# Performance work log

Hardware: AMD Instinct MI355X
Metric: run time of the kernel (lower is better)

Reference implementation:

```python
import math
import jax
import jax.numpy as jnp
from jax import lax

D_MODEL = 1024
BATCH = 16
SEQ = 2048
DEPTH = 4

GRID_W = 64
CTX_LEN = 256
HEAD_DIM = 64
DN_HEADS = 4
DN_WIDTH = DN_HEADS * HEAD_DIM
DN_CHUNK = 64
CONV_W = 5
SWA_HEADS = 8
SWA_KV_HEADS = 2
SWA_GROUP = SWA_HEADS // SWA_KV_HEADS
SWA_WIDTH = SWA_HEADS * HEAD_DIM
SWA_KV_WIDTH = SWA_KV_HEADS * HEAD_DIM
WINDOW = 128
SWA_BLOCK = 128
ROPE_BASE = 10000.0
HG_HEADS = 4
HG_WIDTH = HG_HEADS * HEAD_DIM
HG_CHUNK = 64
D_MIX = DN_WIDTH + SWA_WIDTH + HG_WIDTH
D_FF = 4 * D_MODEL
N_MOD = 6
EPS = 1e-6
F32 = jnp.float32
IN_SIZES = (3 * DN_WIDTH, DN_WIDTH, 2 * DN_HEADS, 2 * DN_HEADS,
            SWA_WIDTH, SWA_KV_WIDTH, SWA_KV_WIDTH,
            HG_WIDTH, 2 * HG_WIDTH, HG_WIDTH, HG_WIDTH)
D_IN = 4 * DN_WIDTH + 4 * DN_HEADS + SWA_WIDTH + 2 * SWA_KV_WIDTH + 5 * HG_WIDTH


def rmsnorm(x, gain):
    xf = x.astype(F32)
    y = xf * lax.rsqrt(jnp.mean(xf * xf, axis=-1, keepdims=True) + EPS)
    return (y * gain.astype(F32)).astype(x.dtype)


def modulate(h, shift, scale):
    return h * (1 + scale) + shift


def to_heads(a, n):
    B, T, _ = a.shape
    return a.reshape(B, T, n, -1).transpose(0, 2, 1, 3)


def from_heads(a):
    B, H, T, d = a.shape
    return a.transpose(0, 2, 1, 3).reshape(B, T, H * d)


def l2norm(a):
    a = a.astype(F32)
    return a * lax.rsqrt(jnp.sum(a * a, axis=-1, keepdims=True) + EPS)


def head_norm_gate(o, gain, gate):
    o = o * lax.rsqrt(jnp.mean(o * o, axis=-1, keepdims=True) + EPS) * gain.astype(F32)
    return (from_heads(o) * jax.nn.silu(gate.astype(F32))).astype(gate.dtype)


def centred_conv(a, w):
    pad = CONV_W // 2
    return lax.conv_general_dilated(a, w[:, None, :], (1,), [(pad, pad)],
                                    dimension_numbers=('NWC', 'WIO', 'NWC'),
                                    feature_group_count=a.shape[-1])


def split_in(p):
    out, start = [], 0
    for size in IN_SIZES:
        out.append(p[..., start:start + size])
        start += size
    return out


def flip_t(a, d):
    return jnp.flip(a, axis=2) if d else a


def to_chunks(a, C):
    B, H, T = a.shape[:3]
    return jnp.moveaxis(a.reshape((B, H, T // C, C) + a.shape[3:]), 2, 0)


def from_chunks(a):
    a = jnp.moveaxis(a, 0, 2)
    return a.reshape(a.shape[:2] + (-1,) + a.shape[4:])


def axial_rope_tables(T):
    rows = T // GRID_W
    row = jnp.repeat(jnp.arange(rows), GRID_W).astype(F32)
    col = jnp.tile(jnp.arange(GRID_W), rows).astype(F32)
    half = HEAD_DIM // 2
    inv = ROPE_BASE ** (-jnp.arange(0, half, 2, dtype=F32) / half)
    ang = jnp.concatenate([row[:, None] * inv, col[:, None] * inv], axis=-1)
    return jnp.cos(ang), jnp.sin(ang)


def apply_rope(a, cos, sin):
    a1, a2 = a[..., :HEAD_DIM // 2], a[..., HEAD_DIM // 2:]
    return jnp.concatenate([a1 * cos - a2 * sin, a1 * sin + a2 * cos], axis=-1)


def gated_delta_scan(q, k, v, beta, g, S0):
    C = DN_CHUNK
    tri = jnp.tril(jnp.ones((C, C), bool))
    strict = jnp.tril(jnp.ones((C, C), bool), -1)
    eye = jnp.eye(C, dtype=F32)

    def step(S, blk):
        qi, ki, vi, bi, gi = blk
        gc = jnp.cumsum(gi, axis=-1)
        decay = jnp.exp(jnp.where(tri, gc[..., :, None] - gc[..., None, :], -jnp.inf))
        kb = ki * bi[..., None]
        a = jnp.where(strict, jnp.einsum('bhid,bhjd->bhij', kb, ki) * decay, 0.0) + eye
        rhs = jnp.concatenate([vi * bi[..., None], kb * jnp.exp(gc)[..., None]], axis=-1)
        uw = lax.linalg.triangular_solve(a, rhs, left_side=True, lower=True, unit_diagonal=True)
        u, w = uw[..., :HEAD_DIM], uw[..., HEAD_DIM:]
        v_new = u - jnp.einsum('bhck,bhkv->bhcv', w, S)
        scores = jnp.einsum('bhid,bhjd->bhij', qi, ki) * decay
        o = (jnp.einsum('bhck,bhkv->bhcv', qi * jnp.exp(gc)[..., None], S)
             + jnp.einsum('bhij,bhjv->bhiv', scores, v_new))
        g_last = gc[..., -1:]
        S = (S * jnp.exp(g_last)[..., None]
             + jnp.einsum('bhck,bhcv->bhkv', ki * jnp.exp(g_last - gc)[..., None], v_new))
        return S, o

    S, o = lax.scan(step, S0, tuple(to_chunks(t, C) for t in (q, k, v, beta, g)))
    return from_chunks(o), S


def gla_scan(q, k, v, logf, S0):
    C = HG_CHUNK
    tri = jnp.tril(jnp.ones((C, C), bool))[:, :, None]

    def step(S, blk):
        qi, ki, vi, lfi = blk
        bc = jnp.cumsum(lfi, axis=2)
        decay = jnp.exp(jnp.where(tri, bc[:, :, :, None, :] - bc[:, :, None, :, :], -jnp.inf))
        scores = jnp.einsum('bhik,bhijk,bhjk->bhij', qi, decay, ki)
        o = (jnp.einsum('bhij,bhjv->bhiv', scores, vi)
             + jnp.einsum('bhck,bhkv->bhcv', qi * jnp.exp(bc), S))
        b_last = bc[:, :, -1:, :]
        S = (S * jnp.exp(b_last)[:, :, 0, :, None]
             + jnp.einsum('bhck,bhcv->bhkv', ki * jnp.exp(b_last - bc), vi))
        return S, o

    S, o = lax.scan(step, S0, tuple(to_chunks(t, C) for t in (q, k, v, logf)))
    return from_chunks(o), S


def deltanet_group(p_lat, p_ctx, conv_w, A_log, dt_bias, norm_g, need_ctx):
    def prep(qkv, a, b):
        qkv = jax.nn.silu(centred_conv(qkv, conv_w))
        q, k, v = jnp.split(qkv, 3, axis=-1)
        q = l2norm(to_heads(q, DN_HEADS)) * HEAD_DIM ** -0.5
        k = l2norm(to_heads(k, DN_HEADS))
        v = to_heads(v, DN_HEADS).astype(F32)
        B, T, _ = a.shape
        a = a.reshape(B, T, 2, DN_HEADS).astype(F32)
        g = -jnp.exp(A_log.astype(F32)) * jax.nn.softplus(a + dt_bias.astype(F32))
        beta = jax.nn.sigmoid(b.reshape(B, T, 2, DN_HEADS).astype(F32))
        return q, k, v, g.transpose(2, 0, 3, 1), beta.transpose(2, 0, 3, 1)

    qkv_l, gate_l, a_l, b_l = p_lat
    qkv_c, gate_c, a_c, b_c = p_ctx
    ql, kl, vl, gl, bl = prep(qkv_l, a_l, b_l)
    qc, kc, vc, gc, bc = prep(qkv_c, a_c, b_c)
    B, H = ql.shape[:2]
    o_l = jnp.zeros_like(vl)
    o_c = jnp.zeros_like(vc)
    for d in range(2):
        S0 = jnp.zeros((B, H, HEAD_DIM, HEAD_DIM), F32)
        oc, S_ctx = gated_delta_scan(flip_t(qc, d), flip_t(kc, d), flip_t(vc, d),
                                     flip_t(bc[d], d), flip_t(gc[d], d), S0)
        ol, _ = gated_delta_scan(flip_t(ql, d), flip_t(kl, d), flip_t(vl, d),
                                 flip_t(bl[d], d), flip_t(gl[d], d), S_ctx)
        o_l = o_l + flip_t(ol, d)
        o_c = o_c + flip_t(oc, d)
    y_l = head_norm_gate(o_l, norm_g, gate_l)
    y_c = head_norm_gate(o_c, norm_g, gate_c) if need_ctx else None
    return y_l, y_c


def swa_group(q_l, k_l, v_l, q_c, k_c, v_c, sink, cos, sin, need_ctx):
    B, T, _ = q_l.shape
    L = k_c.shape[1]
    nb, Bk = T // SWA_BLOCK, SWA_BLOCK
    scale = HEAD_DIM ** -0.5
    ql = apply_rope(to_heads(q_l, SWA_HEADS).astype(F32), cos, sin) * scale
    kl = apply_rope(to_heads(k_l, SWA_KV_HEADS).astype(F32), cos, sin)
    vl = to_heads(v_l, SWA_KV_HEADS).astype(F32)
    kc = to_heads(k_c, SWA_KV_HEADS).astype(F32)
    vc = to_heads(v_c, SWA_KV_HEADS).astype(F32)
    sink = sink.astype(F32).reshape(SWA_KV_HEADS, SWA_GROUP)
    qb = ql.reshape(B, SWA_KV_HEADS, SWA_GROUP, nb, Bk, HEAD_DIM)

    def band(a):
        ap = jnp.pad(a, ((0, 0), (0, 0), (Bk, Bk), (0, 0))).reshape(B, SWA_KV_HEADS, nb + 2, Bk, HEAD_DIM)
        return jnp.concatenate([ap[:, :, :-2], ap[:, :, 1:-1], ap[:, :, 2:]], axis=3)

    kb, vb = band(kl), band(vl)
    blk = jnp.arange(nb)[:, None]
    qpos = blk * Bk + jnp.arange(Bk)[None, :]
    kpos = (blk - 1) * Bk + jnp.arange(3 * Bk)[None, :]
    valid = ((jnp.abs(qpos[:, :, None] - kpos[:, None, :]) <= WINDOW)
             & (kpos[:, None, :] >= 0) & (kpos[:, None, :] < T))
    s_loc = jnp.where(valid, jnp.einsum('bhgnqd,bhnkd->bhgnqk', qb, kb), -jnp.inf)
    s_ctx = jnp.einsum('bhgnqd,bhld->bhgnql', qb, kc)
    s_sink = jnp.broadcast_to(sink[None, :, :, None, None, None], s_loc.shape[:-1] + (1,))
    p = jax.nn.softmax(jnp.concatenate([s_loc, s_ctx, s_sink], axis=-1), axis=-1)
    o = (jnp.einsum('bhgnqk,bhnkd->bhgnqd', p[..., :3 * Bk], vb)
         + jnp.einsum('bhgnql,bhld->bhgnqd', p[..., 3 * Bk:3 * Bk + L], vc))
    y_l = from_heads(o.reshape(B, SWA_HEADS, T, HEAD_DIM)).astype(q_l.dtype)
    y_c = None
    if need_ctx:
        qc = (to_heads(q_c, SWA_HEADS).astype(F32) * scale).reshape(B, SWA_KV_HEADS, SWA_GROUP, L, HEAD_DIM)
        s_cc = jnp.einsum('bhgld,bhmd->bhglm', qc, kc)
        s_sk = jnp.broadcast_to(sink[None, :, :, None, None], s_cc.shape[:-1] + (1,))
        pc = jax.nn.softmax(jnp.concatenate([s_cc, s_sk], axis=-1), axis=-1)
        oc = jnp.einsum('bhglm,bhmd->bhgld', pc[..., :L], vc)
        y_c = from_heads(oc.reshape(B, SWA_HEADS, L, HEAD_DIM)).astype(q_c.dtype)
    return y_l, y_c


def hgrn2_group(p_lat, p_ctx, lb, norm_g, need_ctx):
    lbh = lb.astype(F32).reshape(2, HG_HEADS, HEAD_DIM)

    def prep(q, f, i):
        B, T, _ = f.shape
        z = f.reshape(B, T, 2, HG_HEADS, HEAD_DIM).astype(F32)
        logf = jnp.logaddexp(jnp.log(lbh), jnp.log1p(-lbh) + jax.nn.log_sigmoid(z))
        k = (1 - lbh) * jax.nn.sigmoid(-z)
        perm = (2, 0, 3, 1, 4)
        return (to_heads(q, HG_HEADS).astype(F32), to_heads(i, HG_HEADS).astype(F32),
                k.transpose(perm), logf.transpose(perm))

    q_l, f_l, i_l, gate_l = p_lat
    q_c, f_c, i_c, gate_c = p_ctx
    ql, vl, kl, lfl = prep(q_l, f_l, i_l)
    qc, vc, kc, lfc = prep(q_c, f_c, i_c)
    B = ql.shape[0]
    o_l = jnp.zeros_like(vl)
    o_c = jnp.zeros_like(vc)
    for d in range(2):
        S0 = jnp.zeros((B, HG_HEADS, HEAD_DIM, HEAD_DIM), F32)
        oc, S_ctx = gla_scan(flip_t(qc, d), flip_t(kc[d], d), flip_t(vc, d), flip_t(lfc[d], d), S0)
        ol, _ = gla_scan(flip_t(ql, d), flip_t(kl[d], d), flip_t(vl, d), flip_t(lfl[d], d), S_ctx)
        o_l = o_l + flip_t(ol, d)
        o_c = o_c + flip_t(oc, d)
    y_l = head_norm_gate(o_l, norm_g, gate_l)
# ... rest of the reference not shown
```

## Files before the change

### kernel.hip

```cpp
#include <hip/hip_runtime.h>
#include <hip/hip_cooperative_groups.h>
#include <cstdio>
#include <cstdint>
namespace cg = cooperative_groups;

__device__ __forceinline__ int lane_id_fresh() { unsigned m = ~0u; asm volatile("" : "+s"(m)); return (int)__builtin_amdgcn_mbcnt_hi(m, __builtin_amdgcn_mbcnt_lo(m, 0u)); }
namespace pg8 {
#define PG8_LAS __attribute__((address_space(3)))
typedef unsigned short bf16_t;
typedef short bf16x8 __attribute__((ext_vector_type(8)));
typedef float f32x4 __attribute__((ext_vector_type(4)));
typedef unsigned u32x4 __attribute__((ext_vector_type(4)));
constexpr int BM = 256, BK = 64, HALF = 128, HTB = HALF * BK * 2  , STAGE_BYTES = 8 * HTB, NXCD = 8, WGM = 8;

__host__ __device__ __forceinline__ int lds_byte(int r, int c) { const int st = (r >> 4) * 2 + (c >> 5), rr = r & 15, cc = c & 31, ob = rr * 64 + cc * 2; return st * 1024 + (ob ^ (((ob >> 9) & 1) << 5)); }
__host__ __device__ __forceinline__ void stage_rc(int b, int& R, int& C) { const int st = b / 1024, sb = b % 1024, swz = sb ^ (((sb >> 9) & 1) << 5); R = (st >> 1) * 16 + swz / 64; C = (st & 1) * 32 + (swz % 64) / 2; }
__host__ __device__ __forceinline__ int perm32(int rho) { const int n = rho >> 4, i = rho & 15; return 8 * (i >> 2) + 4 * n + (i & 3); }

struct Unit { int pm, pn, ks; };
struct Gemm { const bf16_t* A; const bf16_t* Bt; int M, N, K, ldk; };

struct StaticOrder {
    int nM, nN, nwg, G, c;
    __host__ __device__ void init(int M, int N, int G_, int c_) { nM = M / BM; nN = N / BM; nwg = nM * nN; G = G_; c = c_; }
// ... 428 lines not shown
            for (int m = 0; m < 7; ++m) { const int pp = tg + 10 * m; if (pp < 64) { float a0 = 0.f, a1 = 0.f, a2 = 0.f, a3 = 0.f;
#pragma unroll
                for (int t = 0; t < 5; ++t) { const u32x2 raw = *(const LAS u32x2*)(RAW + (pp + t) * RST + c4 * 4);
                    a0 += bflo(raw[0]) * wc[t][0]; a1 += bfhi(raw[0]) * wc[t][1]; a2 += bflo(raw[1]) * wc[t][2]; a3 += bfhi(raw[1]) * wc[t][3]; }
                f32x4 o; o[0] = a0 / (1.f + __expf(-a0)); o[1] = a1 / (1.f + __expf(-a1)); o[2] = a2 / (1.f + __expf(-a2)); o[3] = a3 / (1.f + __expf(-a3));
                *(LAS f32x4*)(cdst + pp * SST) = o; } } }
        __syncthreads();
        { const int t = tid >> 3, part = tid & 7;
          const f32x4 q0 = *(const LAS f32x4*)(qs + t * SST + part * 8), q1 = *(const LAS f32x4*)(qs + t * SST + part * 8 + 4);
          const f32x4 k0 = *(const LAS f32x4*)(ks + t * SST + part * 8), k1 = *(const LAS f32x4*)(ks + t * SST + part * 8 + 4);
          const f32x4 v0 = *(const LAS f32x4*)(vs + t * SST + part * 8), v1 = *(const LAS f32x4*)(vs + t * SST + part * 8 + 4);
          float sq = (q0[0] * q0[0] + q0[1] * q0[1]) + (q0[2] * q0[2] + q0[3] * q0[3]) + (q1[0] * q1[0] + q1[1] * q1[1]) + (q1[2] * q1[2] + q1[3] * q1[3]);
          float sk = (k0[0] * k0[0] + k0[1] * k0[1]) + (k0[2] * k0[2] + k0[3] * k0[3]) + (k1[0] * k1[0] + k1[1] * k1[1]) + (k1[2] * k1[2] + k1[3] * k1[3]);
          sq = sum8(sq); sk = sum8(sk);
          const float rq = rsqrtf(sq + EPS) * 0.125f, rk = rsqrtf(sk + EPS);
          u32x4 qo, ko, vo;
          qo[0] = pk2(q0[0] * rq, q0[1] * rq); qo[1] = pk2(q0[2] * rq, q0[3] * rq); qo[2] = pk2(q1[0] * rq, q1[1] * rq); qo[3] = pk2(q1[2] * rq, q1[3] * rq);
          ko[0] = pk2(k0[0] * rk, k0[1] * rk); ko[1] = pk2(k0[2] * rk, k0[3] * rk); ko[2] = pk2(k1[0] * rk, k1[1] * rk); ko[3] = pk2(k1[2] * rk, k1[3] * rk);
          vo[0] = pk2(v0[0], v0[1]); vo[1] = pk2(v0[2], v0[3]); vo[2] = pk2(v1[0], v1[1]); vo[3] = pk2(v1[2], v1[3]);
          bf16_t* dst = QKV + ((size_t)(base + t) * 4 + h) * 192 + part * 8;
          *(u32x4*)dst = qo; *(u32x4*)(dst + 64) = ko; *(u32x4*)(dst + 128) = vo; }
        __syncthreads();
    }
    { bf16_t* Pw = (bf16_t*)(p.ws + WS_P); const float* rc = (const float*)(p.ws + WS_ROPE); const float* rs = rc + 2048 * 32;
      const int gt = blockIdx.x * NTHR + tid, GT = gridDim.x * NTHR;
      for (int idx = gt; idx < BATCH * SEQ * 8; idx += GT) { const int rl = idx >> 3, rem = idx & 7, kh = rem >> 2, g = rem & 3;
          const int bb = rl >> 11, t = rl & 2047;
          bf16_t* pp = Pw + (size_t)(bb * TPB + CTX + t) * NP + PC_SK + kh * 64 + g * 8;
          const u32x4 r1 = *(const u32x4*)pp, r2 = *(const u32x4*)(pp + 32);
          const f32x4 c0 = *(const f32x4*)(rc + t * 32 + g * 8), c1 = *(const f32x4*)(rc + t * 32 + g * 8 + 4), s0 = *(const f32x4*)(rs + t * 32 + g * 8), s1 = *(const f32x4*)(rs + t * 32 + g * 8 + 4);
          u32x4 o1, o2;
#pragma unroll
          for (int e = 0; e < 4; ++e) { const float xa = bflo(r1[e]), xb = bfhi(r1[e]), ya = bflo(r2[e]), yb = bfhi(r2[e]);
              const float ca = e < 2 ? c0[2 * e] : c1[2 * e - 4], cb = e < 2 ? c0[2 * e + 1] : c1[2 * e - 3], sa = e < 2 ? s0[2 * e] : s1[2 * e - 4], sb = e < 2 ? s0[2 * e + 1] : s1[2 * e - 3];
              o1[e] = pk2(xa * ca - ya * sa, xb * cb - yb * sb); o2[e] = pk2(xa * sa + ya * ca, xb * sb + yb * cb); }
          *(u32x4*)pp = o1; *(u32x4*)(pp + 32) = o2; } }
}

__device__ __forceinline__ void dn_seq(const Params& p, int l, int s, LAS unsigned char* lds, const int wvs) {
    const int tid = wvs * 64 + lane_id_fresh(); const int lane = tid & 63;
    const int b = s >> 3, h = (s >> 1) & 3, d = s & 1;
    LAS bf16_t* QH = (LAS bf16_t*)lds; LAS bf16_t* KH = QH + 64 * HST; LAS bf16_t* VB = KH + 64 * HST; LAS bf16_t* KTT = VB + 64 * HST; LAS bf16_t* LM = KTT + 64 * HST; LAS bf16_t* SCM = LM + 64 * HST; LAS bf16_t* OB = SCM + 64 * HST;
    LAS float* LF = (LAS float*)(OB + 64 * HST);
    LAS bf16_t* DI = (LAS bf16_t*)(LF + 4 * 16 * 17);
    LAS float* GC = (LAS float*)(DI + 4 * 16 * 24); LAS float* EG = GC + 64; LAS float* BETA = EG + 64; LAS float* GL = BETA + 64;
    const bf16_t* QKV = (const bf16_t*)(p.ws + WS_QKV);
    const float* AB = (const float*)(p.ws + WS_AB);
    bf16_t* OD = (bf16_t*)(p.ws + WS_OD) + (size_t)d * M * 512 + h * 64;
    const float nA = -expf(p.dn_A_log[(l * 2 + d) * 4 + h]); const float dtb = p.dn_dt_bias[(l * 2 + d) * 4 + h];
    const int fr = lane & 15, fq = lane >> 4;
    const int V = wvs & 3, half = wvs >> 2;
    const f32x4 zero4 = (f32x4){0.f, 0.f, 0.f, 0.f};
    u32x4 praw[3]; float pa = 0.f, pb_ = 0.f;
    { const int nc0 = d == 0 ? 0 : 3; const int base0 = b * TPB + nc0 * 64;
#pragma unroll
      for (int k = 0; k < 3; ++k) { const int q = tid + NTHR * k; const int rr = q / 24, pc = q - rr * 24; praw[k] = *(const u32x4*)(QKV + ((size_t)(base0 + rr) * 4 + h) * 192 + pc * 8); }
      if (wvs == 0) { const int r = base0 + (d ? 63 - lane : lane); pa = AB[(size_t)r * 16 + d * 4 + h]; pb_ = AB[(size_t)r * 16 + 8 + d * 4 + h]; } }
    f32x4 Sacc[4];
#pragma unroll
    for (int T = 0; T < 4; ++T) Sacc[T] = zero4;
    for (int ci = 0; ci < 36; ++ci) {
        const int nc = d == 0 ? ci : (ci < 4 ? 3 - ci : 39 - ci);
        const int base = b * TPB + nc * 64;
#pragma unroll
        for (int k = 0; k < 3; ++k) { const int q = tid + NTHR * k; const int rr = q / 24, pc = q - rr * 24; const int t = d ? 63 - rr : rr;
            LAS bf16_t* dst = (pc < 8 ? QH : (pc < 16 ? KH : VB)) + t * HST + (pc & 7) * 8; *(LAS u32x4*)dst = praw[k]; }
        const float a_in = pa, b_in = pb_;
        if (ci + 1 < 36) { const int c2 = ci + 1; const int nc2 = d == 0 ? c2 : (c2 < 4 ? 3 - c2 : 39 - c2); const int base2 = b * TPB + nc2 * 64;
#pragma unroll
            for (int k = 0; k < 3; ++k) { const int q = tid + NTHR * k; const int rr = q / 24, pc = q - rr * 24; praw[k] = *(const u32x4*)(QKV + ((size_t)(base2 + rr) * 4 + h) * 192 + pc * 8); }
            if (wvs == 0) { const int r = base2 + (d ? 63 - lane : lane); pa = AB[(size_t)r * 16 + d * 4 + h]; pb_ = AB[(size_t)r * 16 + 8 + d * 4 + h]; } }
        if (wvs == 0) { const float xs = a_in + dtb; const float sp = xs > 15.f ? xs : (xs < -15.f ? __expf(xs) : __logf(1.f + __expf(xs))); float x = nA * sp;
#pragma unroll
            for (int o = 1; o < 64; o <<= 1) { const float y = __shfl_up(x, o); if (lane >= o) x += y; }
            GC[lane] = x; EG[lane] = __expf(x); BETA[lane] = 1.f / (1.f + __expf(-b_in)); if (lane == 63) { GL[0] = x; GL[1] = __expf(x); } }
        __syncthreads();
        { const int t = tid >> 3, part = tid & 7; const u32x4 kr = *(const LAS u32x4*)(KH + t * HST + part * 8); const float ekt = __expf(GL[0] - GC[t]);
#pragma unroll
          for (int e = 0; e < 4; ++e) { KTT[(part * 8 + 2 * e) * HST + t] = bf1(bflo(kr[e]) * ekt); KTT[(part * 8 + 2 * e + 1) * HST + t] = bf1(bfhi(kr[e]) * ekt); } }
        { const int I = wvs >> 1;
#pragma unroll
          for (int jj = 0; jj < 2; ++jj) { const int J = 2 * (wvs & 1) + jj; f32x4 ckk = zero4, cqk = zero4;
#pragma unroll
              for (int kk = 0; kk < 2; ++kk) { const bf16x8 Ak = *(const LAS bf16x8*)(KH + (I * 16 + fr) * HST + kk * 32 + fq * 8), Aq = *(const LAS bf16x8*)(QH + (I * 16 + fr) * HST + kk * 32 + fq * 8);
                  const bf16x8 B = *(const LAS bf16x8*)(KH + (J * 16 + fr) * HST + kk * 32 + fq * 8);
                  ckk = __builtin_amdgcn_mfma_f32_16x16x32_bf16(Ak, B, ckk, 0, 0, 0); cqk = __builtin_amdgcn_mfma_f32_16x16x32_bf16(Aq, B, cqk, 0, 0, 0); }
              const int j = J * 16 + fr; const float gj = GC[j];
#pragma unroll
              for (int r = 0; r < 4; ++r) { const int i = I * 16 + fq * 4 + r; const float dec = __expf(fminf(GC[i] - gj, 0.f));
                  const float lv = j < i ? BETA[i] * ckk[r] * dec : 0.f, sv = j <= i ? cqk[r] * dec : 0.f;
                  LM[i * HST + j] = bf1(lv); SCM[i * HST + j] = bf1(sv); if (I == J) LF[(I * 16 + fq * 4 + r) * 17 + fr] = lv; } }
          if ((2 * (wvs & 1) == I) || (2 * (wvs & 1) + 1 == I)) { asm volatile("s_waitcnt lgkmcnt(0)" ::: "memory");
              if (lane < 16) { const int c = lane; float x[16];
#pragma unroll
                  for (int i = 0; i < 16; ++i) { float acc = (i == c) ? 1.f : 0.f;
#pragma unroll
                      for (int j2 = 0; j2 < i; ++j2) acc -= LF[(I * 16 + i) * 17 + j2] * x[j2];
                      x[i] = acc; DI[(I * 16 + i) * 24 + c] = bf1(acc); } } } }
        __syncthreads();
        f32x4 R[4], QS[2];
        { bf16x8 Bs[2];
#pragma unroll
          for (int s2 = 0; s2 < 2; ++s2) Bs[s2] = packB(Sacc[2 * s2], Sacc[2 * s2 + 1]);
#pragma unroll
          for (int I = 0; I < 4; ++I) { f32x4 c = zero4;
#pragma unroll
              for (int s2 = 0; s2 < 2; ++s2) c = __builtin_amdgcn_mfma_f32_16x16x32_bf16(ldA_perm(KH, I * 16 + fr, s2, fq), Bs[s2], c, 0, 0, 0);
#pragma unroll
              for (int r = 0; r < 4; ++r) { const int i = I * 16 + fq * 4 + r; R[I][r] = BETA[i] * (bflo((unsigned)VB[i * HST + V * 16 + fr]) - EG[i] * c[r]); } }
#pragma unroll
          for (int ii = 0; ii < 2; ++ii) { const int I = 2 * half + ii; f32x4 c = zero4;
#pragma unroll
              for (int s2 = 0; s2 < 2; ++s2) c = __builtin_amdgcn_mfma_f32_16x16x32_bf16(ldA_perm(QH, I * 16 + fr, s2, fq), Bs[s2], c, 0, 0, 0);
              QS[ii] = c; } }
        bf16x8 Bx0, Bx1;
        { bf16x8 AD[4];
#pragma unroll
          for (int I = 0; I < 4; ++I) { const u32x2 lo = *(const LAS u32x2*)(DI + (I * 16 + fr) * 24 + fq * 4); u32x4 av; av[0] = lo[0]; av[1] = lo[1]; av[2] = 0u; av[3] = 0u; AD[I] = __builtin_bit_cast(bf16x8, av); }
          const f32x4 X0 = __builtin_amdgcn_mfma_f32_16x16x32_bf16(AD[0], packB(R[0], zero4), zero4, 0, 0, 0);
          f32x4 T1 = __builtin_amdgcn_mfma_f32_16x16x32_bf16(ldA_perm(LM, 16 + fr, 0, fq), packB(X0, zero4), zero4, 0, 0, 0);
          const f32x4 X1 = __builtin_amdgcn_mfma_f32_16x16x32_bf16(AD[1], packB(R[1] - T1, zero4), zero4, 0, 0, 0);
          Bx0 = packB(X0, X1);
          f32x4 T2 = __builtin_amdgcn_mfma_f32_16x16x32_bf16(ldA_perm(LM, 32 + fr, 0, fq), Bx0, zero4, 0, 0, 0);
          const f32x4 X2 = __builtin_amdgcn_mfma_f32_16x16x32_bf16(AD[2], packB(R[2] - T2, zero4), zero4, 0, 0, 0);
          f32x4 T3 = __builtin_amdgcn_mfma_f32_16x16x32_bf16(ldA_perm(LM, 48 + fr, 0, fq), Bx0, zero4, 0, 0, 0);
          T3 = __builtin_amdgcn_mfma_f32_16x16x32_bf16(ldA_perm(LM, 48 + fr, 1, fq), packB(X2, zero4), T3, 0, 0, 0);
          const f32x4 X3 = __builtin_amdgcn_mfma_f32_16x16x32_bf16(AD[3], packB(R[3] - T3, zero4), zero4, 0, 0, 0);
          Bx1 = packB(X2, X3); }
#pragma unroll
        for (int ii = 0; ii < 2; ++ii) { const int I = 2 * half + ii; f32x4 c;
#pragma unroll
            for (int r = 0; r < 4; ++r) c[r] = EG[I * 16 + fq * 4 + r] * QS[ii][r];
            c = __builtin_amdgcn_mfma_f32_16x16x32_bf16(ldA_perm(SCM, I * 16 + fr, 0, fq), Bx0, c, 0, 0, 0);
            c = __builtin_amdgcn_mfma_f32_16x16x32_bf16(ldA_perm(SCM, I * 16 + fr, 1, fq), Bx1, c, 0, 0, 0);
#pragma unroll
            for (int r = 0; r < 4; ++r) OB[(I * 16 + fq * 4 + r) * HST + V * 16 + fr] = bf1(c[r]); }
        { const float egl = GL[1];
#pragma unroll
          for (int T = 0; T < 4; ++T) { f32x4 c = Sacc[T] * egl;
              c = __builtin_amdgcn_mfma_f32_16x16x32_bf16(ldA_perm(KTT, T * 16 + fr, 0, fq), Bx0, c, 0, 0, 0);
              c = __builtin_amdgcn_mfma_f32_16x16x32_bf16(ldA_perm(KTT, T * 16 + fr, 1, fq), Bx1, c, 0, 0, 0);
              Sacc[T] = c; } }
        __syncthreads();
#pragma unroll
        for (int it = 0; it < 4; ++it) { const int idx = tid + NTHR * it; const int i = idx >> 5, c2 = (idx & 31) * 2; const int row = base + (d ? 63 - i : i);
            *(unsigned*)(OD + (size_t)row * 512 + c2) = *(const LAS unsigned*)(OB + i * HST + c2); }
    }
    __syncthreads();
}

__device__ __forceinline__ void hg_seq(const Params& p, int l, int s, LAS unsigned char* lds, const int wvs) {
    const int tid = wvs * 64 + lane_id_fresh(); const int lane = tid & 63;
    const int b = s >> 3, h = (s >> 1) & 3, d = s & 1;
    LAS bf16_t* QT = (LAS bf16_t*)lds; LAS bf16_t* KT = QT + 64 * HST; LAS bf16_t* QP = KT + 64 * HST; LAS bf16_t* KTT = QP + 64 * HST; LAS bf16_t* VT = KTT + 64 * HST; LAS bf16_t* SC = VT + 64 * HST;
    LAS float* GS = (LAS float*)(SC + 64 * HST); LAS float* MID = GS + 512; LAS float* BLS = MID + 64; LAS float* EBL = BLS + 64; LAS bf16_t* OB = (LAS bf16_t*)(EBL + 64);
    const bf16_t* P = (const bf16_t*)(p.ws + WS_P);
    bf16_t* OD = (bf16_t*)(p.ws + WS_OD) + (size_t)d * M * 512 + 256 + h * 64;
    const int kx = tid & 63, g = tid >> 6;
    const float lb = ((const float*)(p.ws + WS_LB))[(d * DEPTH + l) * 256 + h * 64 + kx];
    const int fr = lane & 15, fq = lane >> 4;
    const int V = wvs & 3, half = wvs >> 2;
    f32x4 Sacc[4];
#pragma unroll
    for (int T = 0; T < 4; ++T) Sacc[T] = (f32x4){0.f, 0.f, 0.f, 0.f};
    unsigned short rq[8], rz[8], rv[8];
    { const int nc = d == 0 ? 0 : 3; const int base = b * TPB + nc * 64;
#pragma unroll
      for (int e = 0; e < 8; ++e) { const int t = g * 8 + e; const int pp = d ? 63 - t : t; const bf16_t* rp = P + (size_t)(base + pp) * NP + h * 64 + kx;
          rq[e] = rp[PC_HQ]; rz[e] = rp[PC_HF + d * 256]; rv[e] = rp[PC_HI]; } }
    for (int ci = 0; ci < 36; ++ci) {
        const int nc = d == 0 ? ci : (ci < 4 ? 3 - ci : 39 - ci);
        const int base = b * TPB + nc * 64;
        float qv[8], kv[8], bc[8]; float run = 0.f;
#pragma unroll
        for (int e = 0; e < 8; ++e) { const float z = bflo(rz[e]); const float sg = 1.f / (1.f + __expf(-z)); const float f = lb + (1.f - lb) * sg;
            run += __logf(f); bc[e] = run; kv[e] = (1.f - lb) * (1.f - sg); qv[e] = bflo(rq[e]); }
        GS[g * 64 + kx] = run;
#pragma unroll
        for (int e = 0; e < 8; ++e) VT[kx * HST + g * 8 + e] = rv[e];
        __syncthreads();
        float mid = 0.f, bl = 0.f;
        { float off = 0.f;
#pragma unroll
          for (int gg = 0; gg < 8; ++gg) { const float x = GS[gg * 64 + kx]; off += (gg < g) ? x : 0.f; mid += (gg < 4) ? x : 0.f; bl += x; }
#pragma unroll
          for (int e = 0; e < 8; ++e) bc[e] += off; }
        if (g == 7) EBL[kx] = __expf(bl);
        if (ci + 1 < 36) { const int c2 = ci + 1; const int nc2 = d == 0 ? c2 : (c2 < 4 ? 3 - c2 : 39 - c2); const int base2 = b * TPB + nc2 * 64;
#pragma unroll
            for (int e = 0; e < 8; ++e) { const int t = g * 8 + e; const int pp = d ? 63 - t : t; const bf16_t* rp = P + (size_t)(base2 + pp) * NP + h * 64 + kx;
                rq[e] = rp[PC_HQ]; rz[e] = rp[PC_HF + d * 256]; rv[e] = rp[PC_HI]; } }
        {
#pragma unroll
          for (int e = 0; e < 8; ++e) { const int t = g * 8 + e; const float E = fminf(fmaxf(bc[e] - mid, -80.f), 80.f);
              const float eq = __expf(E), ek = __expf(-E);
              QT[t * HST + kx] = bf1(qv[e] * eq); KT[t * HST + kx] = bf1(kv[e] * ek);
              QP[t * HST + kx] = bf1(qv[e] * __expf(bc[e])); KTT[kx * HST + t] = bf1(kv[e] * __expf(bl - bc[e])); } }
        __syncthreads();
        { const int I = wvs >> 1;
#pragma unroll
          for (int jj = 0; jj < 2; ++jj) { const int J = 2 * (wvs & 1) + jj; f32x4 c = (f32x4){0.f, 0.f, 0.f, 0.f};
#pragma unroll
              for (int kk = 0; kk < 2; ++kk) { const bf16x8 A = *(const LAS bf16x8*)(QT + (I * 16 + fr) * HST + kk * 32 + fq * 8); const bf16x8 B = *(const LAS bf16x8*)(KT + (J * 16 + fr) * HST + kk * 32 + fq * 8);
                  c = __builtin_amdgcn_mfma_f32_16x16x32_bf16(A, B, c, 0, 0, 0); }
#pragma unroll
              for (int r = 0; r < 4; ++r) { const int i = I * 16 + fq * 4 + r, j = J * 16 + fr; SC[i * HST + j] = bf1(j <= i ? c[r] : 0.f); } } }
        __syncthreads();
        { bf16x8 Bs[2];
#pragma unroll
          for (int s2 = 0; s2 < 2; ++s2) { u32x4 pb; pb[0] = bf1(Sacc[2 * s2][0]) | ((unsigned)bf1(Sacc[2 * s2][1]) << 16); pb[1] = bf1(Sacc[2 * s2][2]) | ((unsigned)bf1(Sacc[2 * s2][3]) << 16); pb[2] = bf1(Sacc[2 * s2 + 1][0]) | ((unsigned)bf1(Sacc[2 * s2 + 1][1]) << 16); pb[3] = bf1(Sacc[2 * s2 + 1][2]) | ((unsigned)bf1(Sacc[2 * s2 + 1][3]) << 16); Bs[s2] = __builtin_bit_cast(bf16x8, pb); }
          bf16x8 Bv[2];
#pragma unroll
          for (int s2 = 0; s2 < 2; ++s2) Bv[s2] = *(const LAS bf16x8*)(VT + (V * 16 + fr) * HST + s2 * 32 + fq * 8);
#pragma unroll
          for (int ii = 0; ii < 2; ++ii) { const int I = 2 * half + ii; f32x4 o = (f32x4){0.f, 0.f, 0.f, 0.f};
#pragma unroll
              for (int s2 = 0; s2 < 2; ++s2) { const LAS bf16_t* ap = QP + (I * 16 + fr) * HST + s2 * 32 + fq * 4; const u32x2 lo = *(const LAS u32x2*)ap, hi = *(const LAS u32x2*)(ap + 16);
                  u32x4 av; av[0] = lo[0]; av[1] = lo[1]; av[2] = hi[0]; av[3] = hi[1];
                  o = __builtin_amdgcn_mfma_f32_16x16x32_bf16(__builtin_bit_cast(bf16x8, av), Bs[s2], o, 0, 0, 0); }
#pragma unroll
              for (int s2 = 0; s2 < 2; ++s2) { const bf16x8 A = *(const LAS bf16x8*)(SC + (I * 16 + fr) * HST + s2 * 32 + fq * 8); o = __builtin_amdgcn_mfma_f32_16x16x32_bf16(A, Bv[s2], o, 0, 0, 0); }
#pragma unroll
              for (int r = 0; r < 4; ++r) { const int i = I * 16 + fq * 4 + r; OB[i * HST + V * 16 + fr] = bf1(o[r]); } }
#pragma unroll
          for (int T = 0; T < 4; ++T) { f32x4 c;
#pragma unroll
              for (int r = 0; r < 4; ++r) c[r] = Sacc[T][r] * EBL[T * 16 + fq * 4 + r];
#pragma unroll
              for (int s2 = 0; s2 < 2; ++s2) { const bf16x8 A = *(const LAS bf16x8*)(KTT + (T * 16 + fr) * HST + s2 * 32 + fq * 8); c = __builtin_amdgcn_mfma_f32_16x16x32_bf16(A, Bv[s2], c, 0, 0, 0); }
              Sacc[T] = c; } }
        __syncthreads();
#pragma unroll
        for (int it = 0; it < 4; ++it) { const int idx = tid + NTHR * it; const int i = idx >> 5, c2 = (idx & 31) * 2; const int row = base + (d ? 63 - i : i);
            *(unsigned*)(OD + (size_t)row * 512 + c2) = *(const LAS unsigned*)(OB + i * HST + c2); }
    }
}

constexpr int KST = 72, VST = 136;
__device__ __forceinline__ void swa_unit(const Params& p, int l, int unit, LAS unsigned char* lds, const int wvs) {
    const int tid = wvs * 64 + lane_id_fresh(); const int lane = tid & 63;
    const int b = unit / 36, rem = unit - b * 36, kvh = rem / 18, qb = rem - kvh * 18;
    const bool qctx = qb < 2;
    const bf16_t* P = (const bf16_t*)(p.ws + WS_P);
    const float* rc = (const float*)(p.ws + WS_ROPE); const float* rs = rc + 2048 * 32;
    bf16_t* Y = (bf16_t*)(p.ws + WS_HY);
    LAS bf16_t* Ks = (LAS bf16_t*)lds; LAS bf16_t* Vt = Ks + 128 * KST;
    const int hh = wvs >> 1, qhalf = wvs & 1, head = kvh * 4 + hh;
    const int fr = lane & 15, fq = lane >> 4;
    const int rowq0 = b * TPB + qb * 128 + qhalf * 64;
    const int f0 = (!qctx && qb == 2) ? 1 : 0, nl = qctx ? 0 : 3 - f0 - (qb == 17 ? 1 : 0), nkb = nl + 2;
#define SWA_BLK(j) ((j) < nl ? qb - 1 + f0 + (j) : (j) - nl)
#define SWA_REL(j) ((j) < nl ? f0 + (j) - 1 : 0)
    bf16x8 qf[4][2];
#pragma unroll
    for (int qt = 0; qt < 4; ++qt) {
        const int row = rowq0 + qt * 16 + fr; const bf16_t* qp = P + (size_t)row * NP + PC_SQ + head * 64 + fq * 8;
        const u32x4 r1 = *(const u32x4*)qp, r2 = *(const u32x4*)(qp + 32);
        float a1[8], a2[8];
#pragma unroll
        for (int e = 0; e < 4; ++e) { a1[2 * e] = bflo(r1[e]); a1[2 * e + 1] = bfhi(r1[e]); a2[2 * e] = bflo(r2[e]); a2[2 * e + 1] = bfhi(r2[e]); }
        if (!qctx) { const int t = (qb - 2) * 128 + qhalf * 64 + qt * 16 + fr; const float* cp = rc + t * 32 + fq * 8; const float* sp = rs + t * 32 + fq * 8;
#pragma unroll
            for (int e = 0; e < 8; ++e) { const float cs = cp[e], sn = sp[e]; const float o1 = a1[e] * cs - a2[e] * sn, o2 = a1[e] * sn + a2[e] * cs; a1[e] = o1; a2[e] = o2; } }
        u32x4 o1, o2;
#pragma unroll
        for (int e = 0; e < 4; ++e) { o1[e] = pk2(a1[2 * e] * 0.125f, a1[2 * e + 1] * 0.125f); o2[e] = pk2(a2[2 * e] * 0.125f, a2[2 * e + 1] * 0.125f); }
        qf[qt][0] = __builtin_bit_cast(bf16x8, o1); qf[qt][1] = __builtin_bit_cast(bf16x8, o2);
    }
    const int skey = tid >> 2, sg = tid & 3;
    const float sink = p.swa_sink[l * 8 + head];
    float mrun[4], lrun[4]; f32x4 O[4][4];
#pragma unroll
    for (int qt = 0; qt < 4; ++qt) { mrun[qt] = sink; lrun[qt] = 1.f;
#pragma unroll
        for (int dv = 0; dv < 4; ++dv) O[qt][dv] = (f32x4){0.f, 0.f, 0.f, 0.f}; }
    for (int j = 0; j < nkb; ++j) {
        const int rel = SWA_REL(j);
        u32x4 kreg[2], vreg[2];
        { const int rowk0 = b * TPB + SWA_BLK(j) * 128; const bf16_t* kp = P + (size_t)(rowk0 + skey) * NP + PC_SK + kvh * 64 + sg * 8;
          kreg[0] = *(const u32x4*)kp; kreg[1] = *(const u32x4*)(kp + 32);
#pragma unroll
          for (int it = 0; it < 2; ++it) { const int idx = tid + NTHR * it; vreg[it] = *(const u32x4*)(P + (size_t)(rowk0 + (idx >> 3)) * NP + PC_SV + kvh * 64 + (idx & 7) * 8); } }
        *(LAS u32x4*)(Ks + skey * KST + sg * 8) = kreg[0]; *(LAS u32x4*)(Ks + skey * KST + 32 + sg * 8) = kreg[1];
#pragma unroll
        for (int it = 0; it < 2; ++it) { const int idx = tid + NTHR * it; const int vk = idx >> 3, vg = idx & 7;
#pragma unroll
            for (int e = 0; e < 4; ++e) { Vt[(vg * 8 + 2 * e) * VST + vk] = (bf16_t)(vreg[it][e] & 0xffffu); Vt[(vg * 8 + 2 * e + 1) * VST + vk] = (bf16_t)(vreg[it][e] >> 16); } }
        __syncthreads();
#pragma unroll
        for (int qp2 = 0; qp2 < 2; ++qp2) {
            f32x4 Sx[2][8];
#pragma unroll
            for (int kt = 0; kt < 8; ++kt) { Sx[0][kt] = (f32x4){0.f, 0.f, 0.f, 0.f}; Sx[1][kt] = (f32x4){0.f, 0.f, 0.f, 0.f};
#pragma unroll
                for (int kk = 0; kk < 2; ++kk) { const bf16x8 A = *(const LAS bf16x8*)(Ks + (kt * 16 + fr) * KST + kk * 32 + fq * 8);
                    Sx[0][kt] = __builtin_amdgcn_mfma_f32_16x16x32_bf16(A, qf[2 * qp2][kk], Sx[0][kt], 0, 0, 0);
                    Sx[1][kt] = __builtin_amdgcn_mfma_f32_16x16x32_bf16(A, qf[2 * qp2 + 1][kk], Sx[1][kt], 0, 0, 0); } }
#pragma unroll
            for (int u = 0; u < 2; ++u) { const int qt = 2 * qp2 + u;
                if (rel != 0) { int qi = qhalf * 64 + qt * 16 + fr; asm volatile("" : "+v"(qi));
#pragma unroll
                    for (int kt = 0; kt < 8; ++kt)
#pragma unroll
                        for (int jx = 0; jx < 4; ++jx) { const int kx = kt * 16 + fq * 4 + jx; const bool ok = rel < 0 ? (kx >= qi) : (kx <= qi); if (!ok) Sx[u][kt][jx] = -1e30f; } }
                float mx = -1e30f;
#pragma unroll
                for (int kt = 0; kt < 8; ++kt) mx = fmaxf(mx, fmaxf(fmaxf(Sx[u][kt][0], Sx[u][kt][1]), fmaxf(Sx[u][kt][2], Sx[u][kt][3])));
                mx = xrow16_max(mx);
                const float mnew = fmaxf(mrun[qt], mx); const float alpha = __expf(mrun[qt] - mnew); mrun[qt] = mnew;
                float rsum = 0.f;
#pragma unroll
                for (int kt = 0; kt < 8; ++kt)
#pragma unroll
                    for (int jx = 0; jx < 4; ++jx) { const float e = __expf(Sx[u][kt][jx] - mnew); Sx[u][kt][jx] = e; rsum += e; }
                rsum = xrow16_sum(rsum);
                lrun[qt] = lrun[qt] * alpha + rsum;
#pragma unroll
                for (int dv = 0; dv < 4; ++dv) O[qt][dv] = O[qt][dv] * alpha; }
#pragma unroll
            for (int ks2 = 0; ks2 < 4; ++ks2) {
                bf16x8 Bp[2];
#pragma unroll
                for (int u = 0; u < 2; ++u) { u32x4 pb; pb[0] = pk2(Sx[u][2 * ks2][0], Sx[u][2 * ks2][1]); pb[1] = pk2(Sx[u][2 * ks2][2], Sx[u][2 * ks2][3]); pb[2] = pk2(Sx[u][2 * ks2 + 1][0], Sx[u][2 * ks2 + 1][1]); pb[3] = pk2(Sx[u][2 * ks2 + 1][2], Sx[u][2 * ks2 + 1][3]); Bp[u] = __builtin_bit_cast(bf16x8, pb); }
#pragma unroll
                for (int dv = 0; dv < 4; ++dv) { const LAS bf16_t* vp = Vt + (dv * 16 + fr) * VST + ks2 * 32 + fq * 4;
                    const u32x2 lo = *(const LAS u32x2*)vp, hi = *(const LAS u32x2*)(vp + 16);
                    u32x4 av; av[0] = lo[0]; av[1] = lo[1]; av[2] = hi[0]; av[3] = hi[1]; const bf16x8 Av = __builtin_bit_cast(bf16x8, av);
                    O[2 * qp2][dv] = __builtin_amdgcn_mfma_f32_16x16x32_bf16(Av, Bp[0], O[2 * qp2][dv], 0, 0, 0);
                    O[2 * qp2 + 1][dv] = __builtin_amdgcn_mfma_f32_16x16x32_bf16(Av, Bp[1], O[2 * qp2 + 1][dv], 0, 0, 0); }
            }
        }
        __syncthreads();
    }
#undef SWA_BLK
#undef SWA_REL
#pragma unroll
    for (int qt = 0; qt < 4; ++qt) { const float inv = 1.f / lrun[qt]; const int row = rowq0 + qt * 16 + fr;
#pragma unroll
        for (int dv = 0; dv < 4; ++dv) { u32x2 o2; o2[0] = pk2(O[qt][dv][0] * inv, O[qt][dv][1] * inv); o2[1] = pk2(O[qt][dv][2] * inv, O[qt][dv][3] * inv);
            *(u32x2*)(Y + (size_t)row * D + 256 + head * 64 + dv * 16 + fq * 4) = o2; } }
}

__device__ __forceinline__ void phase_mixers(const Params& p, int l, LAS unsigned char* lds, const int wvs) {
    for (int s = blockIdx.x; s < 256; s += gridDim.x) { if (s < 128) dn_seq(p, l, s, lds, wvs); else hg_seq(p, l, s - 128, lds, wvs); }
    unsigned* ctr = (unsigned*)(p.ws + WS_CTL) + 64 * (1 + l);
    LAS int* su = (LAS int*)(lds + 140 * 1024);
    for (;;) {
        __syncthreads();
        if (wvs == 0 && lane_id_fresh() == 0) su[0] = (int)atomicAdd(ctr, 1u);
        __syncthreads();
        const int unit = su[0];
        if (unit >= 576) break;
        swa_unit(p, l, unit, lds, wvs);
    }
}

__device__ __forceinline__ void phase_finalize(const Params& p, int l, const int wvs) {
    const int tid = wvs * 64 + lane_id_fresh(); const int lane = tid & 63, w = tid >> 6;
    const int gw = blockIdx.x * NWAVES + w, NGW = gridDim.x * NWAVES;
    const bf16_t* P = (const bf16_t*)(p.ws + WS_P);
    const bf16_t* OD0 = (const bf16_t*)(p.ws + WS_OD); const bf16_t* OD1 = OD0 + (size_t)M * 512;
    bf16_t* Y = (bf16_t*)(p.ws + WS_HY);
    const int seg = lane >> 3, d0 = (lane & 7) * 8;
    const int hd = seg & 3; const bool isdn = seg < 4;
    const float* gain = (isdn ? p.dn_norm : p.hg_norm) + l * 64 + d0;
    const f32x4 g0 = *(const f32x4*)gain, g1 = *(const f32x4*)(gain + 4);
    const int ocol = (isdn ? 0 : 256) + hd * 64 + d0, gcol = (isdn ? PC_DNG : PC_HG) + hd * 64 + d0, ycol = (isdn ? 0 : 768) + hd * 64 + d0;
    for (int r = gw; r < M; r += NGW) {
        const u32x4 a = *(const u32x4*)(OD0 + (size_t)r * 512 + ocol), bq = *(const u32x4*)(OD1 + (size_t)r * 512 + ocol), gt = *(const u32x4*)(P + (size_t)r * NP + gcol);
        float o[8]; float ss = 0.f;
#pragma unroll
        for (int e = 0; e < 4; ++e) { o[2 * e] = bflo(a[e]) + bflo(bq[e]); o[2 * e + 1] = bfhi(a[e]) + bfhi(bq[e]); ss += o[2 * e] * o[2 * e] + o[2 * e + 1] * o[2 * e + 1]; }
        ss = sum8(ss);
        const float rms = rsqrtf(ss * (1.f / 64.f) + EPS);
        u32x4 y;
#pragma unroll
        for (int e = 0; e < 4; ++e) { const float ga = bflo(gt[e]), gb = bfhi(gt[e]);
            const float ge0 = e < 2 ? g0[2 * e] : g1[2 * e - 4], ge1 = e < 2 ? g0[2 * e + 1] : g1[2 * e - 3];
            y[e] = pk2(o[2 * e] * rms * ge0 * siluf(ga), o[2 * e + 1] * rms * ge1 * siluf(gb)); }
        *(u32x4*)(Y + (size_t)r * D + ycol) = y;
    }
}

__device__ __forceinline__ void phase_final(const Params& p, const int wvs) {
    const int tid = wvs * 64 + lane_id_fresh(); const int lane = tid & 63, w = tid >> 6;
    const int gw = blockIdx.x * NWAVES + w, NGW = gridDim.x * NWAVES;
    for (int r = gw; r < BATCH * SEQ; r += NGW) {
        f32x4* xr = (f32x4*)(p.out + ((size_t)r << 10)) + lane;
// ... 152 lines not shown
```

Before: 6.274 ms.

## Warp-specialize HGRN2 scan: producer waves prepare next chunk while consumer waves compute

Splits the 8 waves of the HGRN2 sequential chunk scan into producer waves, which load and prepare gated Q/K/V tiles for the next chunk into a double-buffered LDS region, and consumer waves, which run the intra-chunk MFMA, state update and output store for the current chunk. Barriers per chunk drop from four to two. Fully masked upper-triangular score tiles are skipped. This hides global loads and exp/log preprocessing behind MFMA work, at the cost of more LDS, more registers per producer thread (16 timesteps each), and halving the threads working on each phase.

```diff
diff --git a/kernel.hip b/kernel.hip
--- a/kernel.hip
+++ b/kernel.hip
@@ -604,88 +604,90 @@
 __device__ __forceinline__ void hg_seq(const Params& p, int l, int s, LAS unsigned char* lds, const int wvs) {
     const int tid = wvs * 64 + lane_id_fresh(); const int lane = tid & 63;
     const int b = s >> 3, h = (s >> 1) & 3, d = s & 1;
-    LAS bf16_t* QT = (LAS bf16_t*)lds; LAS bf16_t* KT = QT + 64 * HST; LAS bf16_t* QP = KT + 64 * HST; LAS bf16_t* KTT = QP + 64 * HST; LAS bf16_t* VT = KTT + 64 * HST; LAS bf16_t* SC = VT + 64 * HST;
-    LAS float* GS = (LAS float*)(SC + 64 * HST); LAS float* MID = GS + 512; LAS float* BLS = MID + 64; LAS float* EBL = BLS + 64; LAS bf16_t* OB = (LAS bf16_t*)(EBL + 64);
+    constexpr int BUFB = 5 * 64 * HST * 2;
+    LAS bf16_t* SC = (LAS bf16_t*)(lds + 2 * BUFB); LAS bf16_t* OB = SC + 64 * HST;
+    LAS float* GS = (LAS float*)(OB + 64 * HST); LAS float* EBL = GS + 256;
     const bf16_t* P = (const bf16_t*)(p.ws + WS_P);
     bf16_t* OD = (bf16_t*)(p.ws + WS_OD) + (size_t)d * M * 512 + 256 + h * 64;
-    const int kx = tid & 63, g = tid >> 6;
+    const bool isA = wvs < 4;
+    const int kx = tid & 63, g = wvs & 3;
     const float lb = ((const float*)(p.ws + WS_LB))[(d * DEPTH + l) * 256 + h * 64 + kx];
-    const int fr = lane & 15, fq = lane >> 4;
-    const int V = wvs & 3, half = wvs >> 2;
+    const int fr = lane & 15, fq = lane >> 4, V = wvs & 3;
     f32x4 Sacc[4];
 #pragma unroll
     for (int T = 0; T < 4; ++T) Sacc[T] = (f32x4){0.f, 0.f, 0.f, 0.f};
-    unsigned short rq[8], rz[8], rv[8];
-    { const int nc = d == 0 ? 0 : 3; const int base = b * TPB + nc * 64;
-#pragma unroll
-      for (int e = 0; e < 8; ++e) { const int t = g * 8 + e; const int pp = d ? 63 - t : t; const bf16_t* rp = P + (size_t)(base + pp) * NP + h * 64 + kx;
-          rq[e] = rp[PC_HQ]; rz[e] = rp[PC_HF + d * 256]; rv[e] = rp[PC_HI]; } }
+    unsigned short rq[16], rz[16], rv[16];
+    float qv[16], kv[16], bc[16];
+#define HG_BASE(ci) (b * TPB + ((d == 0) ? (ci) : ((ci) < 4 ? 3 - (ci) : 39 - (ci))) * 64)
+#define HG_LOADRAW(ci) do { const int base_ = HG_BASE(ci); _Pragma("unroll") for (int e = 0; e < 16; ++e) { const int t = g * 16 + e; const int pp = d ? 63 - t : t; const bf16_t* rp = P + (size_t)(base_ + pp) * NP + h * 64 + kx; \
+        rq[e] = rp[PC_HQ]; rz[e] = rp[PC_HF + d * 256]; rv[e] = rp[PC_HI]; } } while (0)
+#define HG_A1(buf) do { LAS bf16_t* VT_ = (LAS bf16_t*)(lds + (buf) * BUFB) + 4 * 64 * HST; float run = 0.f; \
+        _Pragma("unroll") for (int e = 0; e < 16; ++e) { const float z = bflo(rz[e]); const float sg = __builtin_amdgcn_rcpf(1.f + __expf(-z)); const float f = lb + (1.f - lb) * sg; \
+            run += __logf(f); bc[e] = run; kv[e] = (1.f - lb) * (1.f - sg); qv[e] = bflo(rq[e]); VT_[kx * HST + g * 16 + e] = rv[e]; } \
+        GS[g * 64 + kx] = run; } while (0)
+#define HG_A2(buf) do { LAS bf16_t* QT_ = (LAS bf16_t*)(lds + (buf) * BUFB); LAS bf16_t* KT_ = QT_ + 64 * HST; LAS bf16_t* QP_ = KT_ + 64 * HST; LAS bf16_t* KTT_ = QP_ + 64 * HST; \
+        const float g0 = GS[kx], g1 = GS[64 + kx], g2 = GS[128 + kx], g3 = GS[192 + kx]; const float mid = g0 + g1, bl = (g0 + g1) + (g2 + g3); \
+        const float off = (g > 0 ? g0 : 0.f) + (g > 1 ? g1 : 0.f) + (g > 2 ? g2 : 0.f); \
+        if (g == 3) EBL[(buf) * 64 + kx] = __expf(bl); \
+        _Pragma("unroll") for (int e = 0; e < 16; ++e) { const int t = g * 16 + e; const float bce = bc[e] + off; const float E = fminf(fmaxf(bce - mid, -80.f), 80.f); \
+            QT_[t * HST + kx] = bf1(qv[e] * __expf(E)); KT_[t * HST + kx] = bf1(kv[e] * __expf(-E)); \
+            QP_[t * HST + kx] = bf1(qv[e] * __expf(bce)); KTT_[kx * HST + t] = bf1(kv[e] * __expf(bl - bce)); } } while (0)
+    if (isA) { HG_LOADRAW(0); HG_A1(0); }
+    __syncthreads();
+    if (isA) { HG_A2(0); HG_LOADRAW(1); }
+    __syncthreads();
     for (int ci = 0; ci < 36; ++ci) {
-        const int nc = d == 0 ? ci : (ci < 4 ? 3 - ci : 39 - ci);
-        const int base = b * TPB + nc * 64;
-        float qv[8], kv[8], bc[8]; float run = 0.f;
-#pragma unroll
-        for (int e = 0; e < 8; ++e) { const float z = bflo(rz[e]); const float sg = 1.f / (1.f + __expf(-z)); const float f = lb + (1.f - lb) * sg;
-            run += __logf(f); bc[e] = run; kv[e] = (1.f - lb) * (1.f - sg); qv[e] = bflo(rq[e]); }
-        GS[g * 64 + kx] = run;
-#pragma unroll
-        for (int e = 0; e < 8; ++e) VT[kx * HST + g * 8 + e] = rv[e];
-        __syncthreads();
-        float mid = 0.f, bl = 0.f;
-        { float off = 0.f;
-#pragma unroll
-          for (int gg = 0; gg < 8; ++gg) { const float x = GS[gg * 64 + kx]; off += (gg < g) ? x : 0.f; mid += (gg < 4) ? x : 0.f; bl += x; }
-#pragma unroll
-          for (int e = 0; e < 8; ++e) bc[e] += off; }
-        if (g == 7) EBL[kx] = __expf(bl);
-        if (ci + 1 < 36) { const int c2 = ci + 1; const int nc2 = d == 0 ? c2 : (c2 < 4 ? 3 - c2 : 39 - c2); const int base2 = b * TPB + nc2 * 64;
-#pragma unroll
-            for (int e = 0; e < 8; ++e) { const int t = g * 8 + e; const int pp = d ? 63 - t : t; const bf16_t* rp = P + (size_t)(base2 + pp) * NP + h * 64 + kx;
-                rq[e] = rp[PC_HQ]; rz[e] = rp[PC_HF + d * 256]; rv[e] = rp[PC_HI]; } }
-        {
-#pragma unroll
-          for (int e = 0; e < 8; ++e) { const int t = g * 8 + e; const float E = fminf(fmaxf(bc[e] - mid, -80.f), 80.f);
-              const float eq = __expf(E), ek = __expf(-E);
-              QT[t * HST + kx] = bf1(qv[e] * eq); KT[t * HST + kx] = bf1(kv[e] * ek);
-              QP[t * HST + kx] = bf1(qv[e] * __expf(bc[e])); KTT[kx * HST + t] = bf1(kv[e] * __expf(bl - bc[e])); } }
-        __syncthreads();
-        { const int I = wvs >> 1;
-#pragma unroll
-          for (int jj = 0; jj < 2; ++jj) { const int J = 2 * (wvs & 1) + jj; f32x4 c = (f32x4){0.f, 0.f, 0.f, 0.f};
-#pragma unroll
-              for (int kk = 0; kk < 2; ++kk) { const bf16x8 A = *(const LAS bf16x8*)(QT + (I * 16 + fr) * HST + kk * 32 + fq * 8); const bf16x8 B = *(const LAS bf16x8*)(KT + (J * 16 + fr) * HST + kk * 32 + fq * 8);
-                  c = __builtin_amdgcn_mfma_f32_16x16x32_bf16(A, B, c, 0, 0, 0); }
-#pragma unroll
-              for (int r = 0; r < 4; ++r) { const int i = I * 16 + fq * 4 + r, j = J * 16 + fr; SC[i * HST + j] = bf1(j <= i ? c[r] : 0.f); } } }
-        __syncthreads();
-        { bf16x8 Bs[2];
-#pragma unroll
-          for (int s2 = 0; s2 < 2; ++s2) { u32x4 pb; pb[0] = bf1(Sacc[2 * s2][0]) | ((unsigned)bf1(Sacc[2 * s2][1]) << 16); pb[1] = bf1(Sacc[2 * s2][2]) | ((unsigned)bf1(Sacc[2 * s2][3]) << 16); pb[2] = bf1(Sacc[2 * s2 + 1][0]) | ((unsigned)bf1(Sacc[2 * s2 + 1][1]) << 16); pb[3] = bf1(Sacc[2 * s2 + 1][2]) | ((unsigned)bf1(Sacc[2 * s2 + 1][3]) << 16); Bs[s2] = __builtin_bit_cast(bf16x8, pb); }
-          bf16x8 Bv[2];
-#pragma unroll
-          for (int s2 = 0; s2 < 2; ++s2) Bv[s2] = *(const LAS bf16x8*)(VT + (V * 16 + fr) * HST + s2 * 32 + fq * 8);
-#pragma unroll
-          for (int ii = 0; ii < 2; ++ii) { const int I = 2 * half + ii; f32x4 o = (f32x4){0.f, 0.f, 0.f, 0.f};
-#pragma unroll
-              for (int s2 = 0; s2 < 2; ++s2) { const LAS bf16_t* ap = QP + (I * 16 + fr) * HST + s2 * 32 + fq * 4; const u32x2 lo = *(const LAS u32x2*)ap, hi = *(const LAS u32x2*)(ap + 16);
-                  u32x4 av; av[0] = lo[0]; av[1] = lo[1]; av[2] = hi[0]; av[3] = hi[1];
-                  o = __builtin_amdgcn_mfma_f32_16x16x32_bf16(__builtin_bit_cast(bf16x8, av), Bs[s2], o, 0, 0, 0); }
-#pragma unroll
-              for (int s2 = 0; s2 < 2; ++s2) { const bf16x8 A = *(const LAS bf16x8*)(SC + (I * 16 + fr) * HST + s2 * 32 + fq * 8); o = __builtin_amdgcn_mfma_f32_16x16x32_bf16(A, Bv[s2], o, 0, 0, 0); }
-#pragma unroll
-              for (int r = 0; r < 4; ++r) { const int i = I * 16 + fq * 4 + r; OB[i * HST + V * 16 + fr] = bf1(o[r]); } }
-#pragma unroll
-          for (int T = 0; T < 4; ++T) { f32x4 c;
-#pragma unroll
-              for (int r = 0; r < 4; ++r) c[r] = Sacc[T][r] * EBL[T * 16 + fq * 4 + r];
-#pragma unroll
-              for (int s2 = 0; s2 < 2; ++s2) { const bf16x8 A = *(const LAS bf16x8*)(KTT + (T * 16 + fr) * HST + s2 * 32 + fq * 8); c = __builtin_amdgcn_mfma_f32_16x16x32_bf16(A, Bv[s2], c, 0, 0, 0); }
-              Sacc[T] = c; } }
-        __syncthreads();
-#pragma unroll
-        for (int it = 0; it < 4; ++it) { const int idx = tid + NTHR * it; const int i = idx >> 5, c2 = (idx & 31) * 2; const int row = base + (d ? 63 - i : i);
-            *(unsigned*)(OD + (size_t)row * 512 + c2) = *(const LAS unsigned*)(OB + i * HST + c2); }
-    }
+        const int cur = ci & 1, nxt = cur ^ 1;
+        LAS bf16_t* QT = (LAS bf16_t*)(lds + cur * BUFB); LAS bf16_t* KT = QT + 64 * HST; LAS bf16_t* QP = KT + 64 * HST; LAS bf16_t* KTT = QP + 64 * HST; LAS bf16_t* VT = KTT + 64 * HST;
+        if (isA) { if (ci + 1 < 36) HG_A1(nxt); }
+        else {
+            if (ci > 0) { const int basep = HG_BASE(ci - 1); const int u = tid - 256;
+#pragma unroll
+                for (int it = 0; it < 8; ++it) { const int idx = u + 256 * it; const int i = idx >> 5, c2 = (idx & 31) * 2; const int row = basep + (d ? 63 - i : i);
+                    *(unsigned*)(OD + (size_t)row * 512 + c2) = *(const LAS unsigned*)(OB + i * HST + c2); } }
+            { const int I = V;
+#pragma unroll
+              for (int J = 0; J < 4; ++J) { f32x4 c = (f32x4){0.f, 0.f, 0.f, 0.f};
+                  if (J <= I) {
+#pragma unroll
+                      for (int kk = 0; kk < 2; ++kk) { const bf16x8 A = *(const LAS bf16x8*)(QT + (I * 16 + fr) * HST + kk * 32 + fq * 8); const bf16x8 B = *(const LAS bf16x8*)(KT + (J * 16 + fr) * HST + kk * 32 + fq * 8);
+                          c = __builtin_amdgcn_mfma_f32_16x16x32_bf16(A, B, c, 0, 0, 0); } }
+#pragma unroll
+                  for (int r = 0; r < 4; ++r) { const int i = I * 16 + fq * 4 + r, j = J * 16 + fr; SC[i * HST + j] = bf1(j <= i ? c[r] : 0.f); } } }
+        }
+        __syncthreads();
+        if (isA) { if (ci + 1 < 36) { HG_A2(nxt); if (ci + 2 < 36) HG_LOADRAW(ci + 2); } }
+        else {
+            bf16x8 Bs[2], Bv[2];
+#pragma unroll
+            for (int s2 = 0; s2 < 2; ++s2) { Bs[s2] = packB(Sacc[2 * s2], Sacc[2 * s2 + 1]); Bv[s2] = *(const LAS bf16x8*)(VT + (V * 16 + fr) * HST + s2 * 32 + fq * 8); }
+#pragma unroll
+            for (int I = 0; I < 4; ++I) { f32x4 o = (f32x4){0.f, 0.f, 0.f, 0.f};
+#pragma unroll
+                for (int s2 = 0; s2 < 2; ++s2) o = __builtin_amdgcn_mfma_f32_16x16x32_bf16(ldA_perm(QP, I * 16 + fr, s2, fq), Bs[s2], o, 0, 0, 0);
+#pragma unroll
+                for (int s2 = 0; s2 < 2; ++s2) { const bf16x8 A = *(const LAS bf16x8*)(SC + (I * 16 + fr) * HST + s2 * 32 + fq * 8); o = __builtin_amdgcn_mfma_f32_16x16x32_bf16(A, Bv[s2], o, 0, 0, 0); }
+#pragma unroll
+                for (int r = 0; r < 4; ++r) OB[(I * 16 + fq * 4 + r) * HST + V * 16 + fr] = bf1(o[r]); }
+#pragma unroll
+            for (int T = 0; T < 4; ++T) { f32x4 c;
+#pragma unroll
+                for (int r = 0; r < 4; ++r) c[r] = Sacc[T][r] * EBL[cur * 64 + T * 16 + fq * 4 + r];
+#pragma unroll
+                for (int s2 = 0; s2 < 2; ++s2) { const bf16x8 A = *(const LAS bf16x8*)(KTT + (T * 16 + fr) * HST + s2 * 32 + fq * 8); c = __builtin_amdgcn_mfma_f32_16x16x32_bf16(A, Bv[s2], c, 0, 0, 0); }
+                Sacc[T] = c; }
+        }
+        __syncthreads();
+    }
+    if (!isA) { const int basep = HG_BASE(35); const int u = tid - 256;
+#pragma unroll
+        for (int it = 0; it < 8; ++it) { const int idx = u + 256 * it; const int i = idx >> 5, c2 = (idx & 31) * 2; const int row = basep + (d ? 63 - i : i);
+            *(unsigned*)(OD + (size_t)row * 512 + c2) = *(const LAS unsigned*)(OB + i * HST + c2); } }
+    __syncthreads();
+#undef HG_BASE
+#undef HG_LOADRAW
+#undef HG_A1
+#undef HG_A2
 }
 
 constexpr int KST = 72, VST = 136;
```

Measured after the change: 6.220 ms. Within noise of the previous version (-0.9%).
